# Kernel tuning notes

Hardware: AMD Instinct MI355X
Metric: run time of the kernel (lower is better)

Reference implementation:

```python
"""Hybrid autoregressive decoder trunk: 4 macaron layers with interleaved + parallel causal token mixers.

Even layers: short gated convolution (LFM2 style) and Conformer convolution module run as parallel
channel groups behind one combined input projection and one output projection.
Odd layers: LongNet-style dilated sliding-window attention with ALiBi, three dilation branches
(window, dilation) = (128,1), (512,4), (2048,16) merged per head by their softmax denominators.
Every layer: x += 1/2 FFN1(norm x); x += mixer(norm x); x += 1/2 FFN2(norm x); final RMSNorm.

Input  x: (BATCH, SEQ, D_MODEL) float32.
Output  : (BATCH, SEQ, D_MODEL).
"""
import math
import jax, jax.numpy as jnp
from jax import lax
import numpy as np

D_MODEL = 1024
BATCH = 2
SEQ = 8192
DEPTH = 4

N_EVEN = (DEPTH + 1) // 2
N_ODD = DEPTH // 2
D_FF = 2816
RMS_EPS = 1e-6
LN_EPS = 1e-5
SC_WIDTH = D_MODEL // 2
SC_KERNEL = 3
CM_WIDTH = D_MODEL // 2
CM_KERNEL = 31
IN_AB = 3 * SC_WIDTH + 2 * CM_WIDTH
N_HEADS = 16
HEAD_DIM = D_MODEL // N_HEADS
ATTN_WIDTH = N_HEADS * HEAD_DIM
DILATED_BRANCHES = ((128, 1), (512, 4), (2048, 16))
ATTN_BLOCK = 128
NEG_INF = -1e30


def rms_norm(x, g):
    xf = x.astype(jnp.float32)
    y = xf * lax.rsqrt(jnp.mean(xf * xf, axis=-1, keepdims=True) + RMS_EPS)
    return (y * g.astype(jnp.float32)).astype(x.dtype)


def layer_norm(x, g, b):
    xf = x.astype(jnp.float32)
    mu = jnp.mean(xf, axis=-1, keepdims=True)
    xc = xf - mu
    y = xc * lax.rsqrt(jnp.mean(xc * xc, axis=-1, keepdims=True) + LN_EPS)
    return (y * g.astype(jnp.float32) + b.astype(jnp.float32)).astype(x.dtype)


def swiglu_ffn(x, w_gate_up, w_down):
    gate, up = jnp.split(x @ w_gate_up, 2, axis=-1)
    return (jax.nn.silu(gate) * up) @ w_down


def causal_depthwise_conv(x, w):
    k_len, ch = w.shape
    return lax.conv_general_dilated(
        x, w[:, None, :].astype(x.dtype), window_strides=(1,), padding=[(k_len - 1, 0)],
        dimension_numbers=('NWC', 'WIO', 'NWC'), feature_group_count=ch)


def conv_mixers(h, w_in, a_kernel, b_kernel, b_bias, b_ln_g, b_ln_b, w_out):
    z = h @ w_in
    a_b, a_c, a_x, b_val, b_gate = jnp.split(
        z, [SC_WIDTH, 2 * SC_WIDTH, 3 * SC_WIDTH, 3 * SC_WIDTH + CM_WIDTH], axis=-1)
    y_a = a_b * causal_depthwise_conv(a_c * a_x, a_kernel)
    u = b_val * jax.nn.sigmoid(b_gate)
    u = causal_depthwise_conv(u, b_kernel) + b_bias.astype(u.dtype)
    y_b = jax.nn.silu(layer_norm(u, b_ln_g, b_ln_b))
    return jnp.concatenate([y_a, y_b], axis=-1) @ w_out


def alibi_slopes(n_heads):
    return np.array([2.0 ** (-8.0 * (i + 1) / n_heads) for i in range(n_heads)], dtype=np.float32)


def dilated_branch(q, k, v, slopes, window, dil):
    """Causal attention of each query t over keys t, t-dil, ..., t-window (strided gather).
    q, k, v: (B, S, H, Dh). Returns normalised output (B, S, H, Dh) f32 and log-denominator (B, S, H)."""
    bsz, seq, n_h, d_h = q.shape
    span = window // dil
    assert span <= ATTN_BLOCK
    n_sub = seq // dil
    n_pad = -(-n_sub // ATTN_BLOCK) * ATTN_BLOCK
    n_blk = n_pad // ATTN_BLOCK

    def to_blocks(t):
        t = t.reshape(bsz, n_sub, dil, n_h, d_h).transpose(0, 2, 1, 3, 4)
        t = jnp.pad(t, ((0, 0), (0, 0), (0, n_pad - n_sub), (0, 0), (0, 0)))
        return t.reshape(bsz, dil, n_blk, ATTN_BLOCK, n_h, d_h)

    def with_prev(t):
        prev = jnp.pad(t, ((0, 0), (0, 0), (1, 0), (0, 0), (0, 0), (0, 0)))[:, :, :-1]
        return jnp.concatenate([prev, t], axis=3)

    qb = to_blocks(q.astype(jnp.float32)) * (1.0 / math.sqrt(d_h))
    kk = with_prev(to_blocks(k.astype(jnp.float32)))
    vv = with_prev(to_blocks(v.astype(jnp.float32)))

    scores = jnp.einsum('brnqhd,brnkhd->brnhqk', qb, kk)
    q_pos = jnp.arange(ATTN_BLOCK) + ATTN_BLOCK
    k_pos = jnp.arange(2 * ATTN_BLOCK)
    rel = q_pos[:, None] - k_pos[None, :]
    key_abs = jnp.arange(n_blk)[:, None] * ATTN_BLOCK - ATTN_BLOCK + k_pos[None, :]
    valid = ((rel >= 0) & (rel <= span))[None] & (key_abs >= 0)[:, None, :]
    bias = -slopes[:, None, None] * (dil * rel).astype(jnp.float32)[None]
    scores = jnp.where(valid[None, None, :, None], scores + bias, NEG_INF)
    lse = jax.nn.logsumexp(scores, axis=-1)
    p = jnp.exp(scores - lse[..., None])
    out = jnp.einsum('brnhqk,brnkhd->brnqhd', p, vv)

    out = out.reshape(bsz, dil, n_pad, n_h, d_h)[:, :, :n_sub]
    out = out.transpose(0, 2, 1, 3, 4).reshape(bsz, seq, n_h, d_h)
    lse = lse.transpose(0, 1, 2, 4, 3).reshape(bsz, dil, n_pad, n_h)[:, :, :n_sub]
    lse = lse.transpose(0, 2, 1, 3).reshape(bsz, seq, n_h)
    return out, lse


def dilated_attention(h, w_qkv, w_o):
    bsz, seq, _ = h.shape
    qkv = (h @ w_qkv).reshape(bsz, seq, 3, N_HEADS, HEAD_DIM)
    q, k, v = qkv[:, :, 0], qkv[:, :, 1], qkv[:, :, 2]
    slopes = jnp.asarray(alibi_slopes(N_HEADS))
    branches = [dilated_branch(q, k, v, slopes, w, d) for (w, d) in DILATED_BRANCHES]
    outs = jnp.stack([o for o, _ in branches], axis=0)
    lses = jnp.stack([l for _, l in branches], axis=0)
    alpha = jax.nn.softmax(lses, axis=0)
    o = jnp.einsum('gbsh,gbshd->bshd', alpha, outs)
    return o.reshape(bsz, seq, ATTN_WIDTH).astype(h.dtype) @ w_o


def setup_inputs(seed: int = 0) -> dict:
    key = jax.random.key(seed)
    ks = jax.random.split(key, 24)
    f32 = jnp.float32

    def dense(k, shape, fan_in):
        return jax.random.normal(k, shape, f32) * (fan_in ** -0.5)

    def gain(k, shape):
        return 1.0 + 0.01 * jax.random.normal(k, shape, f32)

    def small(k, shape):
        return 0.02 * jax.random.normal(k, shape, f32)

    return {
        'x': jax.random.normal(ks[0], (BATCH, SEQ, D_MODEL), f32),
        'ffn1_norm': gain(ks[1], (DEPTH, D_MODEL)),
        'ffn1_w_gate_up': dense(ks[2], (DEPTH, D_MODEL, 2 * D_FF), D_MODEL),
        'ffn1_w_down': dense(ks[3], (DEPTH, D_FF, D_MODEL), D_FF),
        'mix_norm': gain(ks[4], (DEPTH, D_MODEL)),
        'ffn2_norm': gain(ks[5], (DEPTH, D_MODEL)),
        'ffn2_w_gate_up': dense(ks[6], (DEPTH, D_MODEL, 2 * D_FF), D_MODEL),
        'ffn2_w_down': dense(ks[7], (DEPTH, D_FF, D_MODEL), D_FF),
        'conv_w_in': dense(ks[8], (N_EVEN, D_MODEL, IN_AB), D_MODEL),
        'conv_a_kernel': dense(ks[9], (N_EVEN, SC_KERNEL, SC_WIDTH), SC_KERNEL),
        'conv_b_kernel': dense(ks[10], (N_EVEN, CM_KERNEL, CM_WIDTH), CM_KERNEL),
        'conv_b_bias': small(ks[11], (N_EVEN, CM_WIDTH)),
        'conv_b_ln_gain': gain(ks[12], (N_EVEN, CM_WIDTH)),
        'conv_b_ln_bias': small(ks[13], (N_EVEN, CM_WIDTH)),
        'conv_w_out': dense(ks[14], (N_EVEN, SC_WIDTH + CM_WIDTH, D_MODEL), SC_WIDTH + CM_WIDTH),
        'attn_w_qkv': dense(ks[15], (N_ODD, D_MODEL, 3 * ATTN_WIDTH), D_MODEL),
        'attn_w_o': dense(ks[16], (N_ODD, ATTN_WIDTH, D_MODEL), ATTN_WIDTH),
        'final_norm': gain(ks[17], (D_MODEL,)),
    }


def reference(x, ffn1_norm, ffn1_w_gate_up, ffn1_w_down, mix_norm, ffn2_norm, ffn2_w_gate_up,
              ffn2_w_down, conv_w_in, conv_a_kernel, conv_b_kernel, conv_b_bias, conv_b_ln_gain,
              conv_b_ln_bias, conv_w_out, attn_w_qkv, attn_w_o, final_norm):
    for layer in range(DEPTH):
        x = x + 0.5 * swiglu_ffn(rms_norm(x, ffn1_norm[layer]), ffn1_w_gate_up[layer], ffn1_w_down[layer])
        h = rms_norm(x, mix_norm[layer])
        i = layer // 2
        if layer % 2 == 0:
            x = x + conv_mixers(h, conv_w_in[i], conv_a_kernel[i], conv_b_kernel[i], conv_b_bias[i],
                                conv_b_ln_gain[i], conv_b_ln_bias[i], conv_w_out[i])
        else:
            x = x + dilated_attention(h, attn_w_qkv[i], attn_w_o[i])
        x = x + 0.5 * swiglu_ffn(rms_norm(x, ffn2_norm[layer]), ffn2_w_gate_up[layer], ffn2_w_down[layer])
    return rms_norm(x, final_norm)
```

## Files before the change

### kernel.hip

```cpp
#include <hip/hip_runtime.h>
#include <hip/hip_cooperative_groups.h>
#include <cstdio>
#include <cstdint>
namespace cg = cooperative_groups;
namespace pg8 {
#define PG8_LAS __attribute__((address_space(3)))
typedef unsigned short bf16_t;
typedef short bf16x8 __attribute__((ext_vector_type(8)));
typedef float f32x4 __attribute__((ext_vector_type(4)));
typedef unsigned u32x4 __attribute__((ext_vector_type(4)));
constexpr int BM = 256, BK = 64, HALF = 128, HTB = HALF * BK * 2  , STAGE_BYTES = 8 * HTB, NXCD = 8, WGM = 8;

__host__ __device__ __forceinline__ int lds_byte(int r, int c) { const int st = (r >> 4) * 2 + (c >> 5), rr = r & 15, cc = c & 31, ob = rr * 64 + cc * 2; return st * 1024 + (ob ^ (((ob >> 9) & 1) << 5)); }
__host__ __device__ __forceinline__ void stage_rc(int b, int& R, int& C) { const int st = b / 1024, sb = b % 1024, swz = sb ^ (((sb >> 9) & 1) << 5); R = (st >> 1) * 16 + swz / 64; C = (st & 1) * 32 + (swz % 64) / 2; }
__host__ __device__ __forceinline__ int perm32(int rho) { const int n = rho >> 4, i = rho & 15; return 8 * (i >> 2) + 4 * n + (i & 3); }

struct Unit { int pm, pn; };
struct Gemm { const bf16_t* A; const bf16_t* Bt; int M, N, K; };

struct StaticOrder {
    int nM, nN, nwg, G, c;
    __host__ __device__ void init(int M, int N, int G_, int c_) { nM = M / BM; nN = N / BM; nwg = nM * nN; G = G_; c = c_; }
    __host__ __device__ bool next(int i, Unit& u) const {
        const long L = (long)i * G + c; if (L >= nwg) return false;
// ... 143 lines not shown
            PG8_WAIT_V(6); PG8_BAR; PG8_MMA(1, 1, At, B1); PG8_BAR;
            PG8_LDB(B0, 1, 0); PG8_SCHED; PG8_LDA(At, 1, 0); PG8_STAGE(PG8_SA(0, 1), a2 + hstep, voffA);
            PG8_WAIT_L(8); PG8_BAR; PG8_WAIT_L(0); PG8_MMA(0, 0, At, B0); PG8_BAR; PG8_SCHED;
            PG8_LDB(B1, 1, 1); PG8_STAGE(PG8_SB(1, 0), b3, voffB);
            PG8_BAR; PG8_WAIT_L(0); PG8_MMA(0, 1, At, B1); PG8_BAR;
            PG8_LDA(At, 1, 1); PG8_STAGE(PG8_SA(1, 0), a3, voffA);
            PG8_BAR; PG8_WAIT_L(0); PG8_MMA(1, 0, At, B0); PG8_BAR; PG8_SCHED;
            PG8_STAGE(PG8_SB(1, 1), b3 + hstep, voffB);
            PG8_WAIT_V(6); PG8_BAR; PG8_MMA(1, 1, At, B1); PG8_BAR;
            }
        }
        if constexpr (ALIGN_EPI) { if (wr == 0) PG8_BAR; }
        if constexpr (!Epi::AFTER_DRAIN) { E(acc, cur, wr, wc, fr, fq); S.done(cur); }
        if (!has_next) break;
#pragma unroll
        for (int a = 0; a < 2; ++a)
#pragma unroll
            for (int b = 0; b < 2; ++b)
#pragma unroll
                for (int m = 0; m < 4; ++m)
#pragma unroll
                    for (int n = 0; n < 2; ++n) acc[a][b][m][n] = (f32x4){0.f, 0.f, 0.f, 0.f};
        cur = nxt; cA = nA; cB = nB; ++ui;
        if constexpr (ALIGN_EPI) { if (wr == 1) PG8_BAR; }
    }
    PG8_WAIT_V(0);
    if constexpr (!ALIGN_EPI) { if (wr == 0) PG8_BAR; }
    PG8_BAR;
    if constexpr (Epi::AFTER_DRAIN) { E.fused(acc, cur, wr, wc, fr, fq, lds, wid, lane); S.done(cur); }
#undef PG8_SA
#undef PG8_SB
#undef PG8_STAGE
#undef PG8_LDA
#undef PG8_LDB
#undef PG8_MMA
#undef PG8_WAIT_V
#undef PG8_WAIT_L
#undef PG8_BAR
#undef PG8_SCHED
}
}

#ifndef MK_N_LAUNCHES
#define MK_N_LAUNCHES 1
#endif
constexpr int NWAVES = 8;
constexpr int BATCH = 2, SEQ = 8192, D = 1024, FF = 2816, M = BATCH * SEQ, DEPTH = 4;
constexpr int NIN_CONV = 2560, NQKV = 3072, NHEAD = 16;
constexpr size_t MiB = 1u << 20;
constexpr size_t WS_CTL = 0, CTL_ZERO_BYTES = 2 * MiB;
constexpr size_t WS_SS = 64 * 1024;
constexpr size_t WS_LSE = 2 * MiB;
constexpr size_t WS_W = 8 * MiB, W_STRIDE = 44 * MiB;
constexpr size_t WS_XB = 96 * MiB;
constexpr size_t WS_ACT = 128 * MiB;
constexpr size_t WS_OG = 224 * MiB;
constexpr size_t WS_MG = 320 * MiB;
constexpr size_t WS_END = 352 * MiB;
constexpr size_t OW_GU1 = 0, OW_D1 = OW_GU1 + (size_t)2 * FF * D, OW_MI = OW_D1 + (size_t)D * FF, OW_MO = OW_MI + (size_t)NQKV * D, OW_GU2 = OW_MO + (size_t)D * D, OW_D2 = OW_GU2 + (size_t)2 * FF * D, OW_END = OW_D2 + (size_t)D * FF;
static_assert(OW_END * 2 <= W_STRIDE, "weight buffer");
constexpr int LDS_BYTES = 147456;
constexpr int CW_BAR = 4096;
constexpr int MISC_OFF = 131072 + 320;

#define LAS __attribute__((address_space(3)))
typedef unsigned short bf16;
typedef unsigned v4u __attribute__((ext_vector_type(4)));
typedef unsigned v2u __attribute__((ext_vector_type(2)));
typedef float f32x4 __attribute__((ext_vector_type(4)));
typedef short bf16x8 __attribute__((ext_vector_type(8)));
typedef short s16x4 __attribute__((ext_vector_type(4)));
#define LDS_WAIT() asm volatile("s_waitcnt lgkmcnt(0)" ::: "memory")
__device__ __forceinline__ unsigned pk2(float lo, float hi) { return pg8::cvt_pk_bf16(lo, hi); }
__device__ __forceinline__ int opq(int x) { asm volatile("" : "+v"(x)); return x; }
__device__ __forceinline__ float bf_lo(unsigned u) { return __uint_as_float(u << 16); }
__device__ __forceinline__ float bf_hi(unsigned u) { return __uint_as_float(u & 0xffff0000u); }
__device__ __forceinline__ float wave_sum(float v) {
#pragma unroll
    for (int o = 1; o < 64; o <<= 1) v += __shfl_xor(v, o);
    return v;
}

__device__ __forceinline__ void cvt_item(const float* __restrict__ W, int K, int N, bf16* WT, int dst_row0, int k0, int n0, const float* __restrict__ g, float cs, LAS float* scr, int lane) {
#pragma unroll 8
    for (int i = 0; i < 32; ++i) { const int kk = 2 * i + (lane >> 5); const float gk = g ? g[k0 + kk] * cs : cs; scr[kk * 33 + (lane & 31)] = W[(size_t)(k0 + kk) * N + n0 + (lane & 31)] * gk; }
    LDS_WAIT(); asm volatile("" ::: "memory");
    const int c = lane & 7;
#pragma unroll
    for (int j = 0; j < 4; ++j) { const int n = (lane >> 3) + 8 * j; const LAS float* s = scr + (8 * c) * 33 + n;
        v4u o; o.x = pk2(s[0 * 33], s[1 * 33]); o.y = pk2(s[2 * 33], s[3 * 33]); o.z = pk2(s[4 * 33], s[5 * 33]); o.w = pk2(s[6 * 33], s[7 * 33]);
        *(v4u*)(WT + (size_t)(dst_row0 + n) * K + k0 + 8 * c) = o; }
    LDS_WAIT(); asm volatile("" ::: "memory");
}
struct LayerW { const float *gu1, *d1, *mi, *mo, *gu2, *d2, *g1, *gm, *g2; int even; };
__device__ __forceinline__ void convert_layer(const LayerW& w, bf16* WB, LAS unsigned char* lds, int gw, int NGW, int wave, int lane) {
    LAS float* scr = (LAS float*)(lds + wave * 16384);
    const int nmi = w.even ? NIN_CONV : NQKV;
    const int I_GU = (D / 64) * (2 * FF / 32), I_D = (FF / 64) * (D / 32), I_MI = (D / 64) * (nmi / 32), I_MO = (D / 64) * (D / 32);
    const int NITEMS = 2 * I_GU + 2 * I_D + I_MI + I_MO;
    for (int it = gw; it < NITEMS; it += NGW) {
        int r = it;
        if (r < 2 * I_GU) { const int second = r >= I_GU; if (second) r -= I_GU;
            const int nblk = 2 * FF / 32, kb = r / nblk, nb = r % nblk, n0 = nb * 32;
            const int j0 = n0 < FF ? n0 : n0 - FF; const int dst = (j0 >> 7) * 256 + (n0 < FF ? 0 : 128) + (j0 & 127);
            cvt_item(second ? w.gu2 : w.gu1, D, 2 * FF, WB + (second ? OW_GU2 : OW_GU1), dst, kb * 64, n0, second ? w.g2 : w.g1, 1.0f, scr, lane); continue; }
        r -= 2 * I_GU;
        if (r < 2 * I_D) { const int second = r >= I_D; if (second) r -= I_D;
            const int nblk = D / 32, kb = r / nblk, nb = r % nblk;
            cvt_item(second ? w.d2 : w.d1, FF, D, WB + (second ? OW_D2 : OW_D1), nb * 32, kb * 64, nb * 32, nullptr, 1.0f, scr, lane); continue; }
        r -= 2 * I_D;
        if (r < I_MI) { const int nblk = nmi / 32, kb = r / nblk, nb = r % nblk, n0 = nb * 32;
            const float cs = (!w.even && n0 < D) ? 0.125f * 1.4426950408889634f : 1.0f;
            cvt_item(w.mi, D, nmi, WB + OW_MI, n0, kb * 64, n0, w.gm, cs, scr, lane); continue; }
        r -= I_MI;
        { const int nblk = D / 32, kb = r / nblk, nb = r % nblk; cvt_item(w.mo, D, D, WB + OW_MO, nb * 32, kb * 64, nb * 32, nullptr, 1.0f, scr, lane); }
    }
}

constexpr int KP = 144;
constexpr int ATT_K = 0, ATT_V = 272 * KP;
__device__ __forceinline__ void attn_phase(LAS unsigned char* lds, const bf16* __restrict__ QKV, bf16* OG, float* LSE, int G, int vcu) {
    const int tid = opq(threadIdx.x), lane = tid & 63, wid = __builtin_amdgcn_readfirstlane(tid >> 6), fr = lane & 15, fq = lane >> 4;
    for (int i = tid; i < 2 * 144; i += 512) { const int which = i / 144, c = i % 144; *(LAS v4u*)(lds + (which ? ATT_V : ATT_K) + 256 * KP + c * 16) = (v4u){0u, 0u, 0u, 0u}; }
    const int total = 3 * BATCH * NHEAD * 64;
    const int per = (total + G - 1) / G, u_beg = vcu * per, u_end = (u_beg + per < total) ? u_beg + per : total;
    v4u kreg[4], vreg[4];
#define ATT_DECODE(u) const int g_ = (u) >> 11, rem_ = (u) & 2047, b_ = rem_ >> 10, h_ = (rem_ >> 6) & 15, rb_ = rem_ & 63, sh_ = 2 * g_, nl_ = 6 - sh_, r_ = rb_ >> nl_, n_ = rb_ & ((1 << nl_) - 1)
#define ATT_PREFETCH(u) do { ATT_DECODE(u); _Pragma("unroll") for (int i = 0; i < 4; ++i) { const int idx = tid + 512 * i, k = idx >> 3, ch = idx & 7; const int j = 128 * (n_ - 1) + k; \
        if (j >= 0) { const bf16* src = QKV + ((size_t)(b_ * SEQ + (j << sh_) + r_)) * NQKV + D + h_ * 64 + ch * 8; kreg[i] = *(const v4u*)src; vreg[i] = *(const v4u*)(src + D); } \
        else { kreg[i] = (v4u){0u, 0u, 0u, 0u}; vreg[i] = (v4u){0u, 0u, 0u, 0u}; } } } while (0)
    if (u_beg < u_end) ATT_PREFETCH(u_beg);
    for (int u = u_beg; u < u_end; ++u) {
        __syncthreads();
#pragma unroll
        for (int i = 0; i < 4; ++i) { const int idx = tid + 512 * i, k = idx >> 3, ch = idx & 7; *(LAS v4u*)(lds + ATT_K + k * KP + ch * 16) = kreg[i]; *(LAS v4u*)(lds + ATT_V + k * KP + ch * 16) = vreg[i]; }
        __syncthreads();
        ATT_DECODE(u);
        const int dil = 1 << sh_;
        const size_t qrow = (size_t)(b_ * SEQ + ((128 * n_ + 16 * wid + fr) << sh_) + r_);
        const bf16* qp = QKV + qrow * NQKV + h_ * 64 + fq * 8;
        const bf16x8 qf0 = *(const bf16x8*)qp, qf1 = *(const bf16x8*)(qp + 32);
        if (u + 1 < u_end) ATT_PREFETCH(u + 1);
        f32x4 s[10];
        const LAS unsigned char* kb = lds + ATT_K + (16 * wid + fr) * KP + fq * 16;
#pragma unroll
        for (int j = 0; j < 10; ++j) { const bf16x8 k0 = *(const LAS bf16x8*)(kb + j * 16 * KP), k1 = *(const LAS bf16x8*)(kb + j * 16 * KP + 64);
            f32x4 a = (f32x4){0.f, 0.f, 0.f, 0.f}; a = __builtin_amdgcn_mfma_f32_16x16x32_bf16(k0, qf0, a, 0, 0, 0); s[j] = __builtin_amdgcn_mfma_f32_16x16x32_bf16(k1, qf1, a, 0, 0, 0); }
        const float cb = __builtin_amdgcn_exp2f(-0.5f * (float)(h_ + 1)) * (float)dil * 1.4426950408889634f;
        const int kmin = (n_ > 0) ? 0 : 128;
        float mx = -1e30f;
#pragma unroll
        for (int j = 0; j < 10; ++j)
#pragma unroll
            for (int r = 0; r < 4; ++r) { const int rel = 128 + fr - 16 * j - 4 * fq - r, k = 16 * wid + 16 * j + 4 * fq + r; const bool ok = (rel >= 0) && (rel <= 128) && (k >= kmin);
                const float v = ok ? s[j][r] - cb * (float)rel : -1e30f; s[j][r] = v; mx = fmaxf(mx, v); }
        mx = fmaxf(mx, __shfl_xor(mx, 16)); mx = fmaxf(mx, __shfl_xor(mx, 32));
        float l = 0.f;
#pragma unroll
        for (int j = 0; j < 10; ++j)
#pragma unroll
            for (int r = 0; r < 4; ++r) { const float p = __builtin_amdgcn_exp2f(s[j][r] - mx); s[j][r] = p; l += p; }
        l += __shfl_xor(l, 16); l += __shfl_xor(l, 32);
        f32x4 o[4];
#pragma unroll
        for (int dt = 0; dt < 4; ++dt) o[dt] = (f32x4){0.f, 0.f, 0.f, 0.f};
        const LAS unsigned char* vb = lds + ATT_V + (16 * wid + 4 * fq + (fr >> 2)) * KP + (fr & 3) * 8;
#pragma unroll
        for (int gk = 0; gk < 5; ++gk) {
            v4u pw; pw.x = pk2(s[2 * gk][0], s[2 * gk][1]); pw.y = pk2(s[2 * gk][2], s[2 * gk][3]); pw.z = pk2(s[2 * gk + 1][0], s[2 * gk + 1][1]); pw.w = pk2(s[2 * gk + 1][2], s[2 * gk + 1][3]);
            const bf16x8 pb = __builtin_bit_cast(bf16x8, pw);
#pragma unroll
            for (int dt = 0; dt < 4; ++dt) {
                const s16x4 lo = __builtin_bit_cast(s16x4, __builtin_amdgcn_ds_read_tr16_b64_v4i16((LAS s16x4*)(vb + gk * 32 * KP + dt * 32)));
                const s16x4 hi = __builtin_bit_cast(s16x4, __builtin_amdgcn_ds_read_tr16_b64_v4i16((LAS s16x4*)(vb + gk * 32 * KP + 16 * KP + dt * 32)));
                const bf16x8 vf = (bf16x8){lo[0], lo[1], lo[2], lo[3], hi[0], hi[1], hi[2], hi[3]};
                o[dt] = __builtin_amdgcn_mfma_f32_16x16x32_bf16(vf, pb, o[dt], 0, 0, 0);
            }
        }
        const float il = __builtin_amdgcn_rcpf(l);
        bf16* op = OG + (size_t)g_ * M * D + qrow * D + h_ * 64 + 4 * fq;
#pragma unroll
        for (int dt = 0; dt < 4; ++dt) { v2u w; w.x = pk2(o[dt][0] * il, o[dt][1] * il); w.y = pk2(o[dt][2] * il, o[dt][3] * il); *(v2u*)(op + dt * 16) = w; }
        if (fq == 0) LSE[(size_t)g_ * M * NHEAD + qrow * NHEAD + h_] = mx + __builtin_amdgcn_logf(l);
    }
#undef ATT_DECODE
#undef ATT_PREFETCH
}
__device__ __forceinline__ void merge_phase(const bf16* __restrict__ OG, const float* __restrict__ LSE, bf16* MG, int G, int bid) {
    const size_t nth = (size_t)G * 512;
    const int tid = opq(threadIdx.x);
    for (size_t idx = (size_t)bid * 512 + tid; idx < (size_t)M * 128; idx += nth) {
        const size_t row = idx >> 7; const int c = (int)(idx & 127), h = c >> 3;
        const float l0 = LSE[row * NHEAD + h], l1 = LSE[(size_t)M * NHEAD + row * NHEAD + h], l2 = LSE[(size_t)2 * M * NHEAD + row * NHEAD + h];
        const float mx = fmaxf(l0, fmaxf(l1, l2));
        float w0 = __builtin_amdgcn_exp2f(l0 - mx), w1 = __builtin_amdgcn_exp2f(l1 - mx), w2 = __builtin_amdgcn_exp2f(l2 - mx);
        const float inv = __builtin_amdgcn_rcpf(w0 + w1 + w2); w0 *= inv; w1 *= inv; w2 *= inv;
        const v4u a = *(const v4u*)(OG + row * D + c * 8), b = *(const v4u*)(OG + (size_t)M * D + row * D + c * 8), cc = *(const v4u*)(OG + (size_t)2 * M * D + row * D + c * 8);
        v4u o;
#pragma unroll
        for (int i = 0; i < 4; ++i) o[i] = pk2(w0 * bf_lo(a[i]) + w1 * bf_lo(b[i]) + w2 * bf_lo(cc[i]), w0 * bf_hi(a[i]) + w1 * bf_hi(b[i]) + w2 * bf_hi(cc[i]));
        *(v4u*)(MG + row * D + c * 8) = o;
    }
}

__device__ __forceinline__ float sigmoidf_(float x) { return __builtin_amdgcn_rcpf(1.0f + __builtin_amdgcn_exp2f(x * -1.4426950408889634f)); }
__device__ __forceinline__ void conv_phase(LAS unsigned char* lds, const bf16* __restrict__ Z, bf16* CAT, const float* __restrict__ wa, const float* __restrict__ wb, const float* __restrict__ bias,
                                           const float* __restrict__ lng, const float* __restrict__ lnb, int G, int vcu) {
    const int tid = opq(threadIdx.x), lane = tid & 63, wid = __builtin_amdgcn_readfirstlane(tid >> 6), cp = tid & 255, th = tid >> 8;
    LAS float* red = (LAS float*)(lds + 62 * 1024);
    for (int unit = vcu; unit < M / 32; unit += G) {
        const int row0 = unit * 32, s0 = row0 & (SEQ - 1);
        __syncthreads();
        for (int it = tid; it < 62 * 64; it += 512) { const int lr = it >> 6, ch = it & 63; v4u o = (v4u){0u, 0u, 0u, 0u};
            if (s0 - 30 + lr >= 0) { const bf16* zp = Z + (size_t)(row0 - 30 + lr) * NIN_CONV + 1536 + ch * 8; const v4u bv = *(const v4u*)zp, bg = *(const v4u*)(zp + 512);
#pragma unroll
                for (int i = 0; i < 4; ++i) o[i] = pk2(bf_lo(bv[i]) * sigmoidf_(bf_lo(bg[i])), bf_hi(bv[i]) * sigmoidf_(bf_hi(bg[i]))); }
            *(LAS v4u*)(lds + lr * 1024 + ch * 16) = o; }
        __syncthreads();
        float acc[16][2];
        { const float b0 = bias[2 * cp], b1 = bias[2 * cp + 1];
#pragma unroll
          for (int t = 0; t < 16; ++t) { acc[t][0] = b0; acc[t][1] = b1; } }
        const LAS unsigned char* up = lds + (th * 16) * 1024 + cp * 4;
#pragma unroll 1
        for (int k = 0; k < 31; ++k) { const float w0 = wb[k * 512 + 2 * cp], w1 = wb[k * 512 + 2 * cp + 1];
#pragma unroll
            for (int t = 0; t < 16; ++t) { const unsigned uu = *(const LAS unsigned*)(up + (t + k) * 1024); acc[t][0] += w0 * bf_lo(uu); acc[t][1] += w1 * bf_hi(uu); } }
#pragma unroll
        for (int t = 0; t < 16; ++t) { const float s1 = wave_sum(acc[t][0] + acc[t][1]), s2 = wave_sum(acc[t][0] * acc[t][0] + acc[t][1] * acc[t][1]);
            if (lane == 0) { red[(wid * 16 + t) * 2] = s1; red[(wid * 16 + t) * 2 + 1] = s2; } }
        __syncthreads();
        { const float g0 = lng[2 * cp], g1 = lng[2 * cp + 1], c0 = lnb[2 * cp], c1 = lnb[2 * cp + 1];
#pragma unroll
          for (int t = 0; t < 16; ++t) { float s1 = 0.f, s2 = 0.f;
#pragma unroll
              for (int w = 0; w < 4; ++w) { s1 += red[((th * 4 + w) * 16 + t) * 2]; s2 += red[((th * 4 + w) * 16 + t) * 2 + 1]; }
              const float mean = s1 * (1.0f / 512.0f), var = fmaxf(s2 * (1.0f / 512.0f) - mean * mean, 0.f), rstd = __builtin_amdgcn_rsqf(var + 1e-5f);
              const float y0 = (acc[t][0] - mean) * rstd * g0 + c0, y1 = (acc[t][1] - mean) * rstd * g1 + c1;
              *(unsigned*)(CAT + (size_t)(row0 + th * 16 + t) * D + 512 + 2 * cp) = pk2(y0 * sigmoidf_(y0), y1 * sigmoidf_(y1)); } }
        { const float a00 = wa[2 * cp], a01 = wa[2 * cp + 1], a10 = wa[512 + 2 * cp], a11 = wa[512 + 2 * cp + 1], a20 = wa[1024 + 2 * cp], a21 = wa[1024 + 2 * cp + 1];
          float p2x = 0.f, p2y = 0.f, p1x = 0.f, p1y = 0.f;
#pragma unroll
          for (int t = -2; t < 16; ++t) { const int s = s0 + th * 16 + t; float px = 0.f, py = 0.f;
              const bf16* zp = Z + (size_t)(row0 + th * 16 + t) * NIN_CONV + 2 * cp;
              if (s >= 0) { const unsigned c = *(const unsigned*)(zp + 512), x = *(const unsigned*)(zp + 1024); px = bf_lo(c) * bf_lo(x); py = bf_hi(c) * bf_hi(x); }
              if (t >= 0) { const unsigned bb = *(const unsigned*)zp;
                  const float y0 = bf_lo(bb) * (a00 * p2x + a10 * p1x + a20 * px), y1 = bf_hi(bb) * (a01 * p2y + a11 * p1y + a21 * py);
                  *(unsigned*)(CAT + (size_t)(row0 + th * 16 + t) * D + 2 * cp) = pk2(y0, y1); }
              p2x = p1x; p2y = p1y; p1x = px; p1y = py; } }
    }
}

typedef __attribute__((address_space(1))) unsigned gu32;
#define XB_TMO      128
#define XB_XCNT(j)  (256  + 64 * (j))
#define XB_XSUB(j)  (1280 + 64 * (j))
#define XB_XGEN(j)  (2304 + 64 * (j))
#define XB_TOP      3328
#define XB_TOPGEN   3392
#define XCD_BAR_WORDS 3456
#define XB_SPIN_CAP (1u << 18)

__device__ __forceinline__ unsigned xb_ld(unsigned* p)              { return __hip_atomic_load(p, __ATOMIC_RELAXED, __HIP_MEMORY_SCOPE_AGENT); }
__device__ __forceinline__ unsigned xb_add(unsigned* p, unsigned v) { return __hip_atomic_fetch_add(p, v, __ATOMIC_RELAXED, __HIP_MEMORY_SCOPE_AGENT); }
__device__ __forceinline__ unsigned xb_xcc_id() { return (unsigned)__builtin_amdgcn_s_getreg((3 << 11) | 20) & 0xFu; }
#define XB_SPIN(cond, bar) do { unsigned _sp = 0; while (cond) { __builtin_amdgcn_s_sleep(1); \
    if ((++_sp & 255u) == 0u) { if (xb_ld(&(bar)[XB_TMO])) break; if (_sp > XB_SPIN_CAP) { atomicAdd(&(bar)[XB_TMO], 1u); break; } } } } while (0)

struct XcdBarrier {
    unsigned* bar; unsigned x;
    volatile LAS unsigned* st;
};

__device__ __forceinline__ XcdBarrier xcd_barrier_post(unsigned* bar, volatile LAS unsigned* st) {
    XcdBarrier b; b.bar = bar; b.x = xb_xcc_id(); b.st = st;
    if (threadIdx.x == 0) (void)xb_add(&bar[XB_XCNT(b.x)], 1u);
    return b;
}
__device__ __forceinline__ void xcd_barrier_complete(unsigned* bar, unsigned x, unsigned& nloc, unsigned& nx) {
    const unsigned G = gridDim.x * gridDim.y * gridDim.z;
    unsigned sum, cnt, mine, sp = 0u;
    for (;;) {
        sum = 0u; cnt = 0u; mine = 0u;
#pragma unroll
        for (unsigned j = 0; j < 16; ++j) { const unsigned c = xb_ld(&bar[XB_XCNT(j)]); sum += c; cnt += (c > 0u) ? 1u : 0u; mine = (j == x) ? c : mine; }
        if (sum == G) break;
        __builtin_amdgcn_s_sleep(1);
        if ((++sp & 255u) == 0u) { if (xb_ld(&bar[XB_TMO])) break; if (sp > XB_SPIN_CAP) { atomicAdd(&bar[XB_TMO], 1u); break; } }
    }
    nloc = mine > 0u ? mine : 1u; nx = cnt > 0u ? cnt : 1u;
}

__device__ __forceinline__ void xcd_barrier(const XcdBarrier& b) {
    asm volatile("s_waitcnt vmcnt(0)" ::: "memory");
    __syncthreads();
    if (threadIdx.x == 0) {
        unsigned* bar = b.bar;
        __builtin_amdgcn_s_waitcnt(0);
        unsigned nloc = b.st[0], nx = b.st[1];
        if (nloc == 0u) { xcd_barrier_complete(bar, b.x, nloc, nx); b.st[0] = nloc; b.st[1] = nx; }
        const unsigned old = xb_add(&bar[XB_XSUB(b.x)], 1u);
        const unsigned gen = old / nloc;
        if (old + 1u == (gen + 1u) * nloc) {
            __builtin_amdgcn_fence(__ATOMIC_RELEASE, "agent");
            asm volatile("s_waitcnt vmcnt(0)" ::: "memory");
            const unsigned og = xb_add(&bar[XB_TOP], 1u);
            const unsigned tg = og / nx;
            if (og + 1u == (tg + 1u) * nx) xb_add(&bar[XB_TOPGEN], 1u);
            else XB_SPIN(xb_ld(&bar[XB_TOPGEN]) == tg, bar);
            __builtin_amdgcn_fence(__ATOMIC_ACQUIRE, "agent");
            xb_add(&bar[XB_XGEN(b.x)], 1u);
            asm volatile("s_waitcnt vmcnt(0)" ::: "memory");
        } else {
            XB_SPIN(xb_ld(&bar[XB_XGEN(b.x)]) == gen, bar);
            __builtin_amdgcn_fence(__ATOMIC_ACQUIRE, "agent");
            asm volatile("s_waitcnt vmcnt(0)" ::: "memory");
        }
    }
    __syncthreads();
}

struct Args { const float* in[18]; float* out; unsigned char* ws; int ph_lo, ph_hi; };
__global__ void __launch_bounds__(NWAVES * 64, 2) mk_fwd(Args args) {
    extern __shared__ __attribute__((aligned(16))) unsigned char lds_raw[];
    LAS unsigned char* lds = (LAS unsigned char*)lds_raw;
    cg::grid_group grid = cg::this_grid();
    for (int u = threadIdx.x; u < (LDS_BYTES - 131072) / 4; u += NWAVES * 64) ((LAS unsigned*)(lds + 131072))[u] = 0u;
    __syncthreads();
    const XcdBarrier xbar = xcd_barrier_post((unsigned*)(args.ws + WS_CTL) + CW_BAR, (volatile LAS unsigned*)(lds + MISC_OFF) + 8);
    const int G = gridDim.x, bx = blockIdx.x, vcu = (G % 8 == 0) ? (bx % 8) * (G / 8) + bx / 8 : bx;
    const int NGW = G * NWAVES;
#define TID_VARS const int tid = opq(threadIdx.x), lane = tid & 63, wave = __builtin_amdgcn_readfirstlane(tid >> 6), gw = vcu * NWAVES + wave; (void)gw; (void)lane
    unsigned char* ws = args.ws;
    float* X = args.out;
    pg8::ss_t* SS = (pg8::ss_t*)(ws + WS_SS); float* LSE = (float*)(ws + WS_LSE);
    bf16* XB = (bf16*)(ws + WS_XB); bf16* ACT = (bf16*)(ws + WS_ACT); bf16* OG = (bf16*)(ws + WS_OG); bf16* MG = (bf16*)(ws + WS_MG);
    const int lo = args.ph_lo, hi = args.ph_hi;
    int ph = 0;
#define PH_ON (ph >= lo && ph < hi)
#define GRID_BAR() do { asm volatile("s_waitcnt vmcnt(0)" ::: "memory"); grid.sync(); __builtin_amdgcn_fence(__ATOMIC_ACQUIRE, "agent"); asm volatile("s_waitcnt vmcnt(0)" ::: "memory"); } while (0)
#ifdef DUP_BAR
#define PH_END do { if (PH_ON && ph + 1 < hi) { GRID_BAR(); GRID_BAR(); } ++ph; } while (0)
#else
#define PH_END do { if (PH_ON && ph + 1 < hi) { if (ph == 0) GRID_BAR(); else xcd_barrier(xbar); } ++ph; } while (0)
#endif
#define MAKE_LW(lw, L) LayerW lw; { const int L_ = (L), i_ = L_ >> 1; lw.even = !(L_ & 1); \
        lw.gu1 = args.in[2] + (size_t)L_ * D * 2 * FF; lw.d1 = args.in[3] + (size_t)L_ * FF * D; lw.gu2 = args.in[6] + (size_t)L_ * D * 2 * FF; lw.d2 = args.in[7] + (size_t)L_ * FF * D; \
        lw.g1 = args.in[1] + L_ * D; lw.gm = args.in[4] + L_ * D; lw.g2 = args.in[5] + L_ * D; \
        lw.mi = lw.even ? args.in[8] + (size_t)i_ * D * NIN_CONV : args.in[15] + (size_t)i_ * D * NQKV; lw.mo = lw.even ? args.in[14] + (size_t)i_ * D * D : args.in[16] + (size_t)i_ * D * D; }

    if (PH_ON) {
        TID_VARS;
        const float* x = args.in[0];
        for (int m = gw; m < M; m += NGW) { const f32x4* xr = (const f32x4*)(x + (size_t)m * D) + lane; f32x4 v[4]; float s = 0.f;
#pragma unroll
            for (int j = 0; j < 4; ++j) { v[j] = xr[64 * j]; s += (v[j].x * v[j].x + v[j].y * v[j].y) + (v[j].z * v[j].z + v[j].w * v[j].w); }
            s = wave_sum(s);
            f32x4* xo = (f32x4*)(X + (size_t)m * D) + lane; v2u* bo = (v2u*)(XB + (size_t)m * D) + lane;
#pragma unroll
            for (int j = 0; j < 4; ++j) { xo[64 * j] = v[j]; v2u w; w.x = pk2(v[j].x, v[j].y); w.y = pk2(v[j].z, v[j].w); bo[64 * j] = w; }
            if (lane == 0) SS[m] = (pg8::ss_t)(s * pg8::SS_SCALE); }
        MAKE_LW(lw, 0); convert_layer(lw, (bf16*)(ws + WS_W), lds, gw, NGW, wave, lane);
    }
    PH_END;

    for (int sb = 0; sb < 3 * DEPTH; ++sb) {
        const int L = sb / 3, kind = sb % 3, even = !(L & 1);
        bf16* WB = (bf16*)(ws + WS_W + (size_t)(L & 1) * W_STRIDE);
        pg8::ss_t* ss_in = SS + (size_t)sb * M; pg8::ss_t* ss_out = SS + (size_t)(sb + 1) * M;
        if (kind != 1) {
            if (PH_ON) { pg8::Gemm g{XB, WB + (kind ? OW_GU2 : OW_GU1), M, 2 * FF, D}; pg8::StaticOrder S; S.init(M, 2 * FF, G, bx);
                pg8::EpiSwiglu E{ACT, FF, ss_in};

#ifndef NO_G1
                pg8::gemm_phase<pg8::EpiSwiglu, pg8::StaticOrder, true, true>(lds, g, S, E);
#endif
            }
            PH_END;
            if (PH_ON) { pg8::Gemm g{ACT, WB + (kind ? OW_D2 : OW_D1), M, D, FF}; pg8::StaticOrder S; S.init(M, D, G, bx);
                pg8::EpiResid E{X, XB, ss_out, 0.5f};
#ifndef NO_G2
                pg8::gemm_phase<pg8::EpiResid, pg8::StaticOrder, true, true>(lds, g, S, E);
#endif
            }
            PH_END;
        } else {
            const int nmi = even ? NIN_CONV : NQKV;
            if (PH_ON) { pg8::Gemm g{XB, WB + OW_MI, M, nmi, D}; pg8::StaticOrder S; S.init(M, nmi, G, bx);
                pg8::EpiScale E{ACT, nmi, ss_in};

#ifndef NO_G3
                pg8::gemm_phase<pg8::EpiScale, pg8::StaticOrder, true, true>(lds, g, S, E);
#endif
            }
            PH_END;
            if (PH_ON) {
                const int i = L >> 1;
                if (even) {
#ifndef NO_CONV
                    conv_phase(lds, ACT, OG, args.in[9] + i * 3 * 512, args.in[10] + i * 31 * 512, args.in[11] + i * 512, args.in[12] + i * 512, args.in[13] + i * 512, G, vcu);
#endif
#ifdef DUP_CONV
                    __syncthreads(); conv_phase(lds, ACT, OG, args.in[9] + i * 3 * 512, args.in[10] + i * 31 * 512, args.in[11] + i * 512, args.in[12] + i * 512, args.in[13] + i * 512, G, vcu);
#endif
                } else {
#ifndef NO_ATT
                    attn_phase(lds, ACT, OG, LSE, G, vcu);
#endif
#ifdef DUP_ATT
                    __syncthreads(); attn_phase(lds, ACT, OG, LSE, G, vcu);
#endif
                }
                if (L + 1 < DEPTH) { __syncthreads(); TID_VARS; MAKE_LW(lw, L + 1); convert_layer(lw, (bf16*)(ws + WS_W + (size_t)((L + 1) & 1) * W_STRIDE), lds, gw, NGW, wave, lane);
#ifdef DUP_CVT
                    convert_layer(lw, (bf16*)(ws + WS_W + (size_t)((L + 1) & 1) * W_STRIDE), lds, gw, NGW, wave, lane);
#endif
                }
            }
            PH_END;
            if (!even) { if (PH_ON) merge_phase(OG, LSE, MG, G, vcu); PH_END; }
            if (PH_ON) { pg8::Gemm g{even ? OG : MG, WB + OW_MO, M, D, D}; pg8::StaticOrder S; S.init(M, D, G, bx);
                pg8::EpiResid E{X, XB, ss_out, 1.0f};
#ifndef NO_G4
                pg8::gemm_phase<pg8::EpiResid, pg8::StaticOrder, true, true>(lds, g, S, E);
#endif
            }
            PH_END;
        }
    }
    if (PH_ON) {
        TID_VARS;
        const float* gf = args.in[17]; const pg8::ss_t* ssf = SS + (size_t)12 * M;
        f32x4 gv[4];
#pragma unroll
        for (int j = 0; j < 4; ++j) gv[j] = ((const f32x4*)gf)[64 * j + lane];
        for (int m = gw; m < M; m += NGW) { f32x4* xr = (f32x4*)(X + (size_t)m * D) + lane; const float rs = pg8::rstd_of(ssf, m);
#pragma unroll
            for (int j = 0; j < 4; ++j) { const f32x4 v = xr[64 * j]; xr[64 * j] = v * rs * gv[j]; } }
    }
    ++ph;
}
constexpr int N_PHASES = 1 + 2 * (2 + 3 + 2) + 2 * (2 + 4 + 2) + 1;

extern "C" void kernel_launch(void* const* d_in, const int* in_sizes, int n_in, void* d_out, int out_size, void* d_ws, size_t ws_size, hipStream_t stream) {
    static int grid = 0;
    if (grid == 0) {
        if (n_in != 18 || in_sizes[0] != M * D || out_size != M * D || ws_size < WS_END) { fprintf(stderr, "kernel_launch: unexpected shapes (n_in %d, in0 %d, out %d, ws %zu)\n", n_in, n_in > 0 ? in_sizes[0] : -1, out_size, ws_size); grid = -1; return; }
        int dev = 0, cus = 0, per_cu = 0;
        hipGetDevice(&dev); hipDeviceGetAttribute(&cus, hipDeviceAttributeMultiprocessorCount, dev);
        if (hipFuncSetAttribute((const void*)mk_fwd, hipFuncAttributeMaxDynamicSharedMemorySize, LDS_BYTES) != hipSuccess) { fprintf(stderr, "kernel_launch: hipFuncSetAttribute failed\n"); grid = -1; return; }
        if (hipOccupancyMaxActiveBlocksPerMultiprocessor(&per_cu, (const void*)mk_fwd, NWAVES * 64, LDS_BYTES) != hipSuccess || per_cu < 1) { fprintf(stderr, "kernel_launch: occupancy query says %d\n", per_cu); per_cu = 1; }
        (void)hipGetLastError();
        grid = cus * (per_cu > 1 ? 1 : per_cu);
    }
    if (grid < 0) return;
    hipMemsetAsync((char*)d_ws + WS_CTL, 0, CTL_ZERO_BYTES, stream);
    Args a{};
    for (int i = 0; i < 18; ++i) a.in[i] = (const float*)d_in[i];
    a.out = (float*)d_out; a.ws = (unsigned char*)d_ws;
#if MK_N_LAUNCHES == 1
    a.ph_lo = 0; a.ph_hi = N_PHASES;
    void* kargs[] = {&a};
    hipError_t e = hipLaunchCooperativeKernel((const void*)mk_fwd, dim3(grid), dim3(NWAVES * 64), kargs, LDS_BYTES, stream);
    if (e != hipSuccess) fprintf(stderr, "kernel_launch: cooperative launch failed: %s (grid %d)\n", hipGetErrorString(e), grid);
#else
    for (int p = 0; p < N_PHASES; ++p) { a.ph_lo = p; a.ph_hi = p + 1; hipLaunchKernelGGL(mk_fwd, dim3(grid), dim3(NWAVES * 64), LDS_BYTES, stream, a); }
#endif
}
```

Baseline: 3.696 ms.

## Overlap weight conversion with GEMM tail waves and register-cache conv weights and loads

The per-layer fp32→bf16 weight conversion is split into two parts and moved out of the mixer phase. Each part now runs on the workgroups left idle by the tail wave of the gate/up GEMM phases, which hides conversion cost behind GEMM imbalance. The depthwise 31-tap conv keeps its weights in registers and reuses each LDS load across all taps through a sliding-window unroll, and global loads are batched ahead of compute in the conv and cvt paths. The risks are higher register pressure and a dependency on the conversion finishing before the next layer uses those weights.

```diff
diff --git a/kernel.hip b/kernel.hip
--- a/kernel.hip
+++ b/kernel.hip
@@ -249,8 +249,11 @@
 }
 
 __device__ __forceinline__ void cvt_item(const float* __restrict__ W, int K, int N, bf16* WT, int dst_row0, int k0, int n0, const float* __restrict__ g, float cs, LAS float* scr, int lane) {
-#pragma unroll 8
-    for (int i = 0; i < 32; ++i) { const int kk = 2 * i + (lane >> 5); const float gk = g ? g[k0 + kk] * cs : cs; scr[kk * 33 + (lane & 31)] = W[(size_t)(k0 + kk) * N + n0 + (lane & 31)] * gk; }
+    float wv[32];
+#pragma unroll
+    for (int i = 0; i < 32; ++i) { const int kk = 2 * i + (lane >> 5); wv[i] = W[(size_t)(k0 + kk) * N + n0 + (lane & 31)]; }
+#pragma unroll
+    for (int i = 0; i < 32; ++i) { const int kk = 2 * i + (lane >> 5); const float gk = g ? g[k0 + kk] * cs : cs; scr[kk * 33 + (lane & 31)] = wv[i] * gk; }
     LDS_WAIT(); asm volatile("" ::: "memory");
     const int c = lane & 7;
 #pragma unroll
@@ -260,22 +263,20 @@
     LDS_WAIT(); asm volatile("" ::: "memory");
 }
 struct LayerW { const float *gu1, *d1, *mi, *mo, *gu2, *d2, *g1, *gm, *g2; int even; };
-__device__ __forceinline__ void convert_layer(const LayerW& w, bf16* WB, LAS unsigned char* lds, int gw, int NGW, int wave, int lane) {
+__device__ __forceinline__ void convert_layer(const LayerW& w, bf16* WB, int part, LAS unsigned char* lds, int gw, int NGW, int wave, int lane) {
     LAS float* scr = (LAS float*)(lds + wave * 16384);
     const int nmi = w.even ? NIN_CONV : NQKV;
     const int I_GU = (D / 64) * (2 * FF / 32), I_D = (FF / 64) * (D / 32), I_MI = (D / 64) * (nmi / 32), I_MO = (D / 64) * (D / 32);
-    const int NITEMS = 2 * I_GU + 2 * I_D + I_MI + I_MO;
+    const int NITEMS = part == 0 ? I_GU + I_D : I_GU + I_D + I_MI + I_MO;
     for (int it = gw; it < NITEMS; it += NGW) {
         int r = it;
-        if (r < 2 * I_GU) { const int second = r >= I_GU; if (second) r -= I_GU;
-            const int nblk = 2 * FF / 32, kb = r / nblk, nb = r % nblk, n0 = nb * 32;
+        if (r < I_GU) { const int nblk = 2 * FF / 32, kb = r / nblk, nb = r % nblk, n0 = nb * 32;
             const int j0 = n0 < FF ? n0 : n0 - FF; const int dst = (j0 >> 7) * 256 + (n0 < FF ? 0 : 128) + (j0 & 127);
-            cvt_item(second ? w.gu2 : w.gu1, D, 2 * FF, WB + (second ? OW_GU2 : OW_GU1), dst, kb * 64, n0, second ? w.g2 : w.g1, 1.0f, scr, lane); continue; }
-        r -= 2 * I_GU;
-        if (r < 2 * I_D) { const int second = r >= I_D; if (second) r -= I_D;
-            const int nblk = D / 32, kb = r / nblk, nb = r % nblk;
-            cvt_item(second ? w.d2 : w.d1, FF, D, WB + (second ? OW_D2 : OW_D1), nb * 32, kb * 64, nb * 32, nullptr, 1.0f, scr, lane); continue; }
-        r -= 2 * I_D;
+            cvt_item(part ? w.gu2 : w.gu1, D, 2 * FF, WB + (part ? OW_GU2 : OW_GU1), dst, kb * 64, n0, part ? w.g2 : w.g1, 1.0f, scr, lane); continue; }
+        r -= I_GU;
+        if (r < I_D) { const int nblk = D / 32, kb = r / nblk, nb = r % nblk;
+            cvt_item(part ? w.d2 : w.d1, FF, D, WB + (part ? OW_D2 : OW_D1), nb * 32, kb * 64, nb * 32, nullptr, 1.0f, scr, lane); continue; }
+        r -= I_D;
         if (r < I_MI) { const int nblk = nmi / 32, kb = r / nblk, nb = r % nblk, n0 = nb * 32;
             const float cs = (!w.even && n0 < D) ? 0.125f * 1.4426950408889634f : 1.0f;
             cvt_item(w.mi, D, nmi, WB + OW_MI, n0, kb * 64, n0, w.gm, cs, scr, lane); continue; }
@@ -288,14 +289,15 @@
 constexpr int ATT_K = 0, ATT_V = 272 * KP;
 __device__ __forceinline__ void attn_phase(LAS unsigned char* lds, const bf16* __restrict__ QKV, bf16* OG, float* LSE, int G, int vcu) {
     const int tid = opq(threadIdx.x), lane = tid & 63, wid = __builtin_amdgcn_readfirstlane(tid >> 6), fr = lane & 15, fq = lane >> 4;
-    for (int i = tid; i < 2 * 144; i += 512) { const int which = i / 144, c = i % 144; *(LAS v4u*)(lds + (which ? ATT_V : ATT_K) + 256 * KP + c * 16) = (v4u){0u, 0u, 0u, 0u}; }
+    const unsigned z1 = (unsigned)opq(0); const v4u zero4 = (v4u){z1, z1, z1, z1};
+    for (int i = tid; i < 2 * 144; i += 512) { const int which = i / 144, c = i % 144; *(LAS v4u*)(lds + (which ? ATT_V : ATT_K) + 256 * KP + c * 16) = zero4; }
     const int total = 3 * BATCH * NHEAD * 64;
     const int per = (total + G - 1) / G, u_beg = vcu * per, u_end = (u_beg + per < total) ? u_beg + per : total;
     v4u kreg[4], vreg[4];
 #define ATT_DECODE(u) const int g_ = (u) >> 11, rem_ = (u) & 2047, b_ = rem_ >> 10, h_ = (rem_ >> 6) & 15, rb_ = rem_ & 63, sh_ = 2 * g_, nl_ = 6 - sh_, r_ = rb_ >> nl_, n_ = rb_ & ((1 << nl_) - 1)
 #define ATT_PREFETCH(u) do { ATT_DECODE(u); _Pragma("unroll") for (int i = 0; i < 4; ++i) { const int idx = tid + 512 * i, k = idx >> 3, ch = idx & 7; const int j = 128 * (n_ - 1) + k; \
         if (j >= 0) { const bf16* src = QKV + ((size_t)(b_ * SEQ + (j << sh_) + r_)) * NQKV + D + h_ * 64 + ch * 8; kreg[i] = *(const v4u*)src; vreg[i] = *(const v4u*)(src + D); } \
-        else { kreg[i] = (v4u){0u, 0u, 0u, 0u}; vreg[i] = (v4u){0u, 0u, 0u, 0u}; } } } while (0)
+        else { kreg[i] = zero4; vreg[i] = zero4; } } } while (0)
     if (u_beg < u_end) ATT_PREFETCH(u_beg);
     for (int u = u_beg; u < u_end; ++u) {
         __syncthreads();
@@ -375,24 +377,33 @@
                                            const float* __restrict__ lng, const float* __restrict__ lnb, int G, int vcu) {
     const int tid = opq(threadIdx.x), lane = tid & 63, wid = __builtin_amdgcn_readfirstlane(tid >> 6), cp = tid & 255, th = tid >> 8;
     LAS float* red = (LAS float*)(lds + 62 * 1024);
+    const unsigned z1 = (unsigned)opq(0); const v4u zero4 = (v4u){z1, z1, z1, z1};
+    float w0[31], w1[31];
+#pragma unroll
+    for (int k = 0; k < 31; ++k) { const v2u w = *(const v2u*)(wb + k * 512 + 2 * cp); w0[k] = __uint_as_float(w.x); w1[k] = __uint_as_float(w.y); }
     for (int unit = vcu; unit < M / 32; unit += G) {
         const int row0 = unit * 32, s0 = row0 & (SEQ - 1);
         __syncthreads();
-        for (int it = tid; it < 62 * 64; it += 512) { const int lr = it >> 6, ch = it & 63; v4u o = (v4u){0u, 0u, 0u, 0u};
-            if (s0 - 30 + lr >= 0) { const bf16* zp = Z + (size_t)(row0 - 30 + lr) * NIN_CONV + 1536 + ch * 8; const v4u bv = *(const v4u*)zp, bg = *(const v4u*)(zp + 512);
-#pragma unroll
-                for (int i = 0; i < 4; ++i) o[i] = pk2(bf_lo(bv[i]) * sigmoidf_(bf_lo(bg[i])), bf_hi(bv[i]) * sigmoidf_(bf_hi(bg[i]))); }
-            *(LAS v4u*)(lds + lr * 1024 + ch * 16) = o; }
+#pragma unroll 1
+        for (int hb = 0; hb < 2; ++hb) { v4u bv[4], bg[4];
+#pragma unroll
+          for (int i = 0; i < 4; ++i) { const int it = tid + 512 * (4 * hb + i), lr = it >> 6, ch = it & 63; bv[i] = zero4; bg[i] = zero4;
+              if (it < 62 * 64 && s0 - 30 + lr >= 0) { const bf16* zp = Z + (size_t)(row0 - 30 + lr) * NIN_CONV + 1536 + ch * 8; bv[i] = *(const v4u*)zp; bg[i] = *(const v4u*)(zp + 512); } }
+#pragma unroll
+          for (int i = 0; i < 4; ++i) { const int it = tid + 512 * (4 * hb + i), lr = it >> 6, ch = it & 63; v4u o;
+#pragma unroll
+              for (int e = 0; e < 4; ++e) o[e] = pk2(bf_lo(bv[i][e]) * sigmoidf_(bf_lo(bg[i][e])), bf_hi(bv[i][e]) * sigmoidf_(bf_hi(bg[i][e])));
+              if (it < 62 * 64) *(LAS v4u*)(lds + lr * 1024 + ch * 16) = o; } }
         __syncthreads();
         float acc[16][2];
-        { const float b0 = bias[2 * cp], b1 = bias[2 * cp + 1];
+        { const v2u b = *(const v2u*)(bias + 2 * cp); const float b0 = __uint_as_float(b.x), b1 = __uint_as_float(b.y);
 #pragma unroll
           for (int t = 0; t < 16; ++t) { acc[t][0] = b0; acc[t][1] = b1; } }
         const LAS unsigned char* up = lds + (th * 16) * 1024 + cp * 4;
-#pragma unroll 1
-        for (int k = 0; k < 31; ++k) { const float w0 = wb[k * 512 + 2 * cp], w1 = wb[k * 512 + 2 * cp + 1];
-#pragma unroll
-            for (int t = 0; t < 16; ++t) { const unsigned uu = *(const LAS unsigned*)(up + (t + k) * 1024); acc[t][0] += w0 * bf_lo(uu); acc[t][1] += w1 * bf_hi(uu); } }
+#pragma unroll
+        for (int j = 0; j < 46; ++j) { const unsigned uu = *(const LAS unsigned*)(up + j * 1024); const float ul = bf_lo(uu), uh = bf_hi(uu);
+#pragma unroll
+            for (int t = 0; t < 16; ++t) { const int k = j - t; if (k >= 0 && k < 31) { acc[t][0] += w0[k] * ul; acc[t][1] += w1[k] * uh; } } }
 #pragma unroll
         for (int t = 0; t < 16; ++t) { const float s1 = wave_sum(acc[t][0] + acc[t][1]), s2 = wave_sum(acc[t][0] * acc[t][0] + acc[t][1] * acc[t][1]);
             if (lane == 0) { red[(wid * 16 + t) * 2] = s1; red[(wid * 16 + t) * 2 + 1] = s2; } }
@@ -406,13 +417,15 @@
               const float y0 = (acc[t][0] - mean) * rstd * g0 + c0, y1 = (acc[t][1] - mean) * rstd * g1 + c1;
               *(unsigned*)(CAT + (size_t)(row0 + th * 16 + t) * D + 512 + 2 * cp) = pk2(y0 * sigmoidf_(y0), y1 * sigmoidf_(y1)); } }
         { const float a00 = wa[2 * cp], a01 = wa[2 * cp + 1], a10 = wa[512 + 2 * cp], a11 = wa[512 + 2 * cp + 1], a20 = wa[1024 + 2 * cp], a21 = wa[1024 + 2 * cp + 1];
+          unsigned zc[18], zx[18], zb[16];
+#pragma unroll
+          for (int t = -2; t < 16; ++t) { const int s = s0 + th * 16 + t; const bf16* zp = Z + (size_t)(row0 + th * 16 + t) * NIN_CONV + 2 * cp; zc[t + 2] = 0u; zx[t + 2] = 0u;
+              if (s >= 0) { zc[t + 2] = *(const unsigned*)(zp + 512); zx[t + 2] = *(const unsigned*)(zp + 1024); }
+              if (t >= 0) zb[t] = *(const unsigned*)zp; }
           float p2x = 0.f, p2y = 0.f, p1x = 0.f, p1y = 0.f;
 #pragma unroll
-          for (int t = -2; t < 16; ++t) { const int s = s0 + th * 16 + t; float px = 0.f, py = 0.f;
-              const bf16* zp = Z + (size_t)(row0 + th * 16 + t) * NIN_CONV + 2 * cp;
-              if (s >= 0) { const unsigned c = *(const unsigned*)(zp + 512), x = *(const unsigned*)(zp + 1024); px = bf_lo(c) * bf_lo(x); py = bf_hi(c) * bf_hi(x); }
-              if (t >= 0) { const unsigned bb = *(const unsigned*)zp;
-                  const float y0 = bf_lo(bb) * (a00 * p2x + a10 * p1x + a20 * px), y1 = bf_hi(bb) * (a01 * p2y + a11 * p1y + a21 * py);
+          for (int t = -2; t < 16; ++t) { const float px = bf_lo(zc[t + 2]) * bf_lo(zx[t + 2]), py = bf_hi(zc[t + 2]) * bf_hi(zx[t + 2]);
+              if (t >= 0) { const float y0 = bf_lo(zb[t]) * (a00 * p2x + a10 * p1x + a20 * px), y1 = bf_hi(zb[t]) * (a01 * p2y + a11 * p1y + a21 * py);
                   *(unsigned*)(CAT + (size_t)(row0 + th * 16 + t) * D + 2 * cp) = pk2(y0, y1); }
               p2x = p1x; p2y = p1y; p1x = px; p1y = py; } }
     }
@@ -527,7 +540,7 @@
 #pragma unroll
             for (int j = 0; j < 4; ++j) { xo[64 * j] = v[j]; v2u w; w.x = pk2(v[j].x, v[j].y); w.y = pk2(v[j].z, v[j].w); bo[64 * j] = w; }
             if (lane == 0) SS[m] = (pg8::ss_t)(s * pg8::SS_SCALE); }
-        MAKE_LW(lw, 0); convert_layer(lw, (bf16*)(ws + WS_W), lds, gw, NGW, wave, lane);
+        MAKE_LW(lw, 0); convert_layer(lw, (bf16*)(ws + WS_W), 0, lds, gw, NGW, wave, lane);
     }
     PH_END;
 
@@ -542,12 +555,22 @@
 #ifndef NO_G1
                 pg8::gemm_phase<pg8::EpiSwiglu, pg8::StaticOrder, true, true>(lds, g, S, E);
 #endif
+#ifdef DUP_G1
+                xcd_barrier(xbar); pg8::gemm_phase<pg8::EpiSwiglu, pg8::StaticOrder, true, true>(lds, g, S, E);
+#endif
+                { const int nwg = (M / 256) * (2 * FF / 256), ntail = nwg % G, cl = (kind == 0) ? L : L + 1;
+                  if (ntail > 0 && bx >= ntail && cl < DEPTH) { TID_VARS; MAKE_LW(lw, cl);
+                      convert_layer(lw, (bf16*)(ws + WS_W + (size_t)(cl & 1) * W_STRIDE), kind == 0 ? 1 : 0, lds, (bx - ntail) * NWAVES + wave, (G - ntail) * NWAVES, wave, lane); }
+                  else if (ntail == 0 && cl < DEPTH) { TID_VARS; MAKE_LW(lw, cl); convert_layer(lw, (bf16*)(ws + WS_W + (size_t)(cl & 1) * W_STRIDE), kind == 0 ? 1 : 0, lds, gw, NGW, wave, lane); } }
             }
             PH_END;
             if (PH_ON) { pg8::Gemm g{ACT, WB + (kind ? OW_D2 : OW_D1), M, D, FF}; pg8::StaticOrder S; S.init(M, D, G, bx);
                 pg8::EpiResid E{X, XB, ss_out, 0.5f};
 #ifndef NO_G2
                 pg8::gemm_phase<pg8::EpiResid, pg8::StaticOrder, true, true>(lds, g, S, E);
+#endif
+#ifdef DUP_G2
+                xcd_barrier(xbar); { pg8::EpiResid E2{X, XB, SS + (size_t)13 * M, 0.0f}; pg8::gemm_phase<pg8::EpiResid, pg8::StaticOrder, true, true>(lds, g, S, E2); }
 #endif
             }
             PH_END;
@@ -576,11 +599,6 @@
 #endif
 #ifdef DUP_ATT
                     __syncthreads(); attn_phase(lds, ACT, OG, LSE, G, vcu);
-#endif
-                }
-                if (L + 1 < DEPTH) { __syncthreads(); TID_VARS; MAKE_LW(lw, L + 1); convert_layer(lw, (bf16*)(ws + WS_W + (size_t)((L + 1) & 1) * W_STRIDE), lds, gw, NGW, wave, lane);
-#ifdef DUP_CVT
-                    convert_layer(lw, (bf16*)(ws + WS_W + (size_t)((L + 1) & 1) * W_STRIDE), lds, gw, NGW, wave, lane);
 #endif
                 }
             }
```

Result: faster. 3.412 ms (-7.7%).
